# Kernel optimization log

Hardware: AMD Instinct MI355X
Metric: run time of the kernel (lower is better)

The kernel has to match this reference:

```python
"""YOCO-style hybrid decoder trunk: HGRN2 self-decoder layer(s) followed by FoX
forgetting-attention cross-decoder layer(s). The cross-decoder layers share one K/V
(plus per-head forget-gate cumulative sums) computed from the residual stream after
the last HGRN2 layer. Each layer is a single mixer sub-layer with a Mamba-style SiLU
gate path, pre-RMSNorm with adaLN shift/scale/gate from a per-sequence condition c.

Inputs:  x (BATCH, SEQ, D_MODEL), c (BATCH, D_MODEL), stacked per-layer weights.
Output:  (BATCH, SEQ, D_MODEL).
"""
import jax, jax.numpy as jnp
from jax import lax

D_MODEL = 1024
BATCH = 8
SEQ = 4096
DEPTH = 2

EXPAND = 2
WIDTH = EXPAND * D_MODEL
HEAD_DIM = 128
A_HEADS = WIDTH // HEAD_DIM
B_HEADS = WIDTH // HEAD_DIM
N_A = DEPTH // 2
N_B = DEPTH - N_A
CHUNK = 64
Q_BLOCK = 128
EPS = 1e-6


def _rms(x, g):
    xf = x.astype(jnp.float32)
    y = xf * lax.rsqrt(jnp.mean(xf * xf, axis=-1, keepdims=True) + EPS)
    return (y * g.astype(jnp.float32)).astype(x.dtype)


def _ada(c, w, b):
    return jax.nn.silu(c) @ w + b


def _hgrn2(h, w_in, lb, onorm_g, w_out):
    """HGRN2: S_t = diag(f_t) S_{t-1} + (1-f_t)^T i_t, o_t = S_t^T q_t, chunkwise."""
    bsz, s, _ = h.shape
    f32 = jnp.float32
    q, fz, i, g = jnp.split(h @ w_in, 4, axis=-1)
    fz = fz.astype(f32)
    logf = jnp.log(lb + (1.0 - lb) * jax.nn.sigmoid(fz))
    k = (1.0 - lb) * jax.nn.sigmoid(-fz)

    def hc(t):
        return t.reshape(bsz, s // CHUNK, CHUNK, A_HEADS, HEAD_DIM).transpose(0, 3, 1, 2, 4)

    q, k, v, logf = hc(q.astype(f32)), hc(k), hc(i.astype(f32)), hc(logf)
    b = jnp.cumsum(logf, axis=3)
    b_last = b[:, :, :, -1:, :]
    q_dec = q * jnp.exp(b)
    k_in = k * jnp.exp(-b)
    k_st = k * jnp.exp(b_last - b)
    causal = jnp.tril(jnp.ones((CHUNK, CHUNK), dtype=bool))
    att = jnp.where(causal, jnp.einsum('bhnck,bhnsk->bhncs', q_dec, k_in), 0.0)
    o_intra = jnp.einsum('bhncs,bhnsv->bhncv', att, v)

    def step(state, xs):
        qd, ks, vv, dl = xs
        o = jnp.einsum('bhck,bhkv->bhcv', qd, state)
        state = dl[..., None] * state + jnp.einsum('bhck,bhcv->bhkv', ks, vv)
        return state, o

    xs = (jnp.moveaxis(q_dec, 2, 0), jnp.moveaxis(k_st, 2, 0), jnp.moveaxis(v, 2, 0),
          jnp.moveaxis(jnp.exp(b_last[:, :, :, 0, :]), 2, 0))
    s0 = jnp.zeros((bsz, A_HEADS, HEAD_DIM, HEAD_DIM), f32)
    _, o_inter = lax.scan(step, s0, xs)
    o = o_intra + jnp.moveaxis(o_inter, 0, 2)
    o = o.transpose(0, 2, 3, 1, 4).reshape(bsz, s, A_HEADS, HEAD_DIM)
    o = _rms(o, onorm_g.reshape(A_HEADS, HEAD_DIM)).reshape(bsz, s, WIDTH).astype(h.dtype)
    return (o * jax.nn.silu(g)) @ w_out


def _shared_kv(x, c, kv_mod_w, kv_mod_b, kv_norm_g, kv_w, kv_fb, k_norm_g):
    """Key-side quantities shared by every FoX layer: normed K, V, cumulative log forget F."""
    bsz, s, _ = x.shape
    shift, scale = jnp.split(_ada(c, kv_mod_w, kv_mod_b), 2, axis=-1)
    h = _rms(x, kv_norm_g) * (1.0 + scale[:, None]) + shift[:, None]
    proj = h @ kv_w
    k = proj[..., :WIDTH].reshape(bsz, s, B_HEADS, HEAD_DIM)
    v = proj[..., WIDTH:2 * WIDTH].reshape(bsz, s, B_HEADS, HEAD_DIM)
    fl = proj[..., 2 * WIDTH:] + kv_fb
    k = _rms(k, k_norm_g).transpose(0, 2, 1, 3)
    v = v.transpose(0, 2, 1, 3)
    F = jnp.cumsum(jax.nn.log_sigmoid(fl.astype(jnp.float32)), axis=1).transpose(0, 2, 1)
    return k, v, F


def _fox(h, w_in, q_norm_g, w_out, k, v, F):
    """Forgetting attention: logit[t,s] = q_t.k_s/sqrt(d) + F_t - F_s, causal, 128-query blocks."""
    bsz, s, _ = h.shape
    q, g = jnp.split(h @ w_in, 2, axis=-1)
    q = _rms(q.reshape(bsz, s, B_HEADS, HEAD_DIM), q_norm_g).transpose(0, 2, 1, 3)
    scale = HEAD_DIM ** -0.5
    outs = []
    for blk in range(s // Q_BLOCK):
        lo, hi = blk * Q_BLOCK, (blk + 1) * Q_BLOCK
        logits = (jnp.einsum('bhqd,bhkd->bhqk', q[:, :, lo:hi], k[:, :, :hi]).astype(jnp.float32) * scale
                  + (F[:, :, lo:hi, None] - F[:, :, None, :hi]))
        mask = (lo + jnp.arange(Q_BLOCK))[:, None] >= jnp.arange(hi)[None, :]
        p = jax.nn.softmax(jnp.where(mask, logits, -jnp.inf), axis=-1)
        outs.append(jnp.einsum('bhqk,bhkd->bhqd', p.astype(v.dtype), v[:, :, :hi]))
    o = jnp.concatenate(outs, axis=2).transpose(0, 2, 1, 3).reshape(bsz, s, WIDTH)
    return (o * jax.nn.silu(g)) @ w_out


def setup_inputs(seed: int = 0) -> dict:
    key = jax.random.key(seed)
    ks = jax.random.split(key, 20)
    n = jax.random.normal
    D, W = D_MODEL, WIDTH
    return {
        "x": n(ks[0], (BATCH, SEQ, D), jnp.float32),
        "c": n(ks[1], (BATCH, D), jnp.float32),
        "mod_w": n(ks[2], (DEPTH, D, 3 * D), jnp.float32) * (0.3 * D ** -0.5),
        "mod_b": n(ks[3], (DEPTH, 3 * D), jnp.float32) * 0.02,
        "norm_g": 1.0 + 0.02 * n(ks[4], (DEPTH, D), jnp.float32),
        "a_w_in": n(ks[5], (N_A, D, 4 * W), jnp.float32) * D ** -0.5,
        "a_lb_logits": 0.5 * n(ks[6], (N_A + 1, W), jnp.float32),
        "a_onorm_g": 1.0 + 0.02 * n(ks[7], (N_A, W), jnp.float32),
        "a_w_out": n(ks[8], (N_A, W, D), jnp.float32) * W ** -0.5,
        "kv_mod_w": n(ks[9], (D, 2 * D), jnp.float32) * (0.3 * D ** -0.5),
        "kv_mod_b": n(ks[10], (2 * D,), jnp.float32) * 0.02,
        "kv_norm_g": 1.0 + 0.02 * n(ks[11], (D,), jnp.float32),
        "kv_w": n(ks[12], (D, 2 * W + B_HEADS), jnp.float32) * D ** -0.5,
        "kv_fb": 2.0 + 0.5 * n(ks[13], (B_HEADS,), jnp.float32),
        "k_norm_g": 1.0 + 0.02 * n(ks[14], (HEAD_DIM,), jnp.float32),
        "b_w_in": n(ks[15], (N_B, D, 2 * W), jnp.float32) * D ** -0.5,
        "b_q_norm_g": 1.0 + 0.02 * n(ks[16], (N_B, HEAD_DIM), jnp.float32),
        "b_w_out": n(ks[17], (N_B, W, D), jnp.float32) * W ** -0.5,
    }


def reference(x, c, mod_w, mod_b, norm_g, a_w_in, a_lb_logits, a_onorm_g, a_w_out,
              kv_mod_w, kv_mod_b, kv_norm_g, kv_w, kv_fb, k_norm_g,
              b_w_in, b_q_norm_g, b_w_out):
    lb_all = jnp.cumsum(jax.nn.softmax(a_lb_logits.astype(jnp.float32), axis=0), axis=0)
    kv = None
    for l in range(DEPTH):
        shift, scale, gate = jnp.split(_ada(c, mod_w[l], mod_b[l]), 3, axis=-1)
        h = _rms(x, norm_g[l]) * (1.0 + scale[:, None]) + shift[:, None]
        if l < N_A:
            y = _hgrn2(h, a_w_in[l], lb_all[l], a_onorm_g[l], a_w_out[l])
        else:
            if l == N_A:
                kv = _shared_kv(x, c, kv_mod_w, kv_mod_b, kv_norm_g, kv_w, kv_fb, k_norm_g)
            j = l - N_A
            y = _fox(h, b_w_in[j], b_q_norm_g[j], b_w_out[j], *kv)
        x = x + gate[:, None] * y
    return x
```

## Files before the change

### kernel.hip

```cpp
#include <hip/hip_runtime.h>
#include <hip/hip_cooperative_groups.h>
#include <cstdio>
#include <cstdint>
namespace cg = cooperative_groups;

#define LAS __attribute__((address_space(3)))
typedef unsigned short bf16_t;
typedef short bf16x8 __attribute__((ext_vector_type(8)));
typedef short s16x4 __attribute__((ext_vector_type(4)));
typedef float f32x4 __attribute__((ext_vector_type(4)));
typedef float f32x16 __attribute__((ext_vector_type(16)));
typedef unsigned u32x4 __attribute__((ext_vector_type(4)));
typedef unsigned u32x2 __attribute__((ext_vector_type(2)));

constexpr int NB = 8, SEQ = 4096, DM = 1024, WD = 2048, NH = 16, HD = 128, BH = NB * NH, TOK = NB * SEQ;
constexpr float EPS = 1e-6f;
constexpr size_t MiB = 1u << 20;
constexpr size_t WS_R0 = 0, WS_R1 = 128 * MiB, WS_R2 = 256 * MiB, WS_XA = 384 * MiB;
constexpr size_t WS_W1 = 448 * MiB, WS_W2 = 464 * MiB, WS_W3KV = 468 * MiB, WS_W3Q = 476 * MiB, WS_W3G = 480 * MiB, WS_W4 = 484 * MiB;
constexpr size_t WS_SM = 488 * MiB;
constexpr size_t WS_MOD0 = WS_SM, WS_MOD1 = WS_SM + 98304, WS_KVMOD = WS_SM + 196608, WS_LB = WS_SM + 262144, WS_WFL = WS_SM + 270336;
constexpr size_t WS_LSG = WS_SM + 1 * MiB, WS_DL = WS_SM + 4 * MiB;
constexpr int LDS_BYTES = 147456;

__device__ __forceinline__ float bf2f(unsigned short h) { return __uint_as_float(((unsigned)h) << 16); }
typedef float f32x2_t __attribute__((ext_vector_type(2))); typedef __bf16 bf16x2_t __attribute__((ext_vector_type(2)));
__device__ __forceinline__ unsigned cvt_pk_bf16(float lo, float hi) { f32x2_t v = {lo, hi}; bf16x2_t b = __builtin_convertvector(v, bf16x2_t); return __builtin_bit_cast(unsigned, b); }
__device__ __forceinline__ unsigned short f2bf(float f) { return (unsigned short)(cvt_pk_bf16(f, 0.f) & 0xffffu); }
__device__ __forceinline__ float wave_sum(float v) {
#pragma unroll
    for (int o = 1; o < 64; o <<= 1) v += __shfl_xor(v, o);
    return v;
}
__device__ __forceinline__ int otid(int wv) { int t = wv * 64 + (int)__builtin_amdgcn_mbcnt_hi(~0u, __builtin_amdgcn_mbcnt_lo(~0u, 0u)); asm volatile("" : "+v"(t)); return t; }
__device__ __forceinline__ float silu_f(float x) { return x * __builtin_amdgcn_rcpf(1.f + __builtin_amdgcn_exp2f(-1.4426950408889634f * x)); }

namespace pg8 {
constexpr int BM = 256, BK = 64, HALF = 128, HTB = HALF * BK * 2, STAGE_BYTES = 8 * HTB, NXCD = 8, WGM = 8;
__host__ __device__ __forceinline__ int lds_byte(int r, int c) { const int st = (r >> 4) * 2 + (c >> 5), rr = r & 15, cc = c & 31, ob = rr * 64 + cc * 2; return st * 1024 + (ob ^ (((ob >> 9) & 1) << 5)); }
__host__ __device__ __forceinline__ void stage_rc(int b, int& R, int& C) { const int st = b / 1024, sb = b % 1024, swz = sb ^ (((sb >> 9) & 1) << 5); R = (st >> 1) * 16 + swz / 64; C = (st & 1) * 32 + (swz % 64) / 2; }
__host__ __device__ __forceinline__ int perm32(int rho) { const int n = rho >> 4, i = rho & 15; return 8 * (i >> 2) + 4 * n + (i & 3); }

struct Unit { int pm, pn; };
struct Gemm { const bf16_t* A; const bf16_t* Bt; int M, N, K; unsigned lda; size_t hsA, bsA; };

struct StaticOrder {
    int nM, nN, nwg, G, c;
    __device__ void init(int M, int N, int G_, int c_) { nM = M / BM; nN = N / BM; nwg = nM * nN; G = G_; c = c_; }
    __device__ bool next(int i, Unit& u) const {
        const long L = (long)i * G + c; if (L >= nwg) return false;
        int wgid = (int)L; { const int q = nwg / NXCD, r = nwg % NXCD, xcd = wgid % NXCD, off = wgid / NXCD; wgid = (xcd < r ? xcd * (q + 1) : r * (q + 1) + (xcd - r) * q) + off; }
        const int nig = WGM * nN, gid = wgid / nig, fm = gid * WGM, gsz = (nM - fm) < WGM ? (nM - fm) : WGM;
        u.pm = fm + ((wgid % nig) % gsz); u.pn = (wgid % nig) / gsz; return true;
    }
};

struct EpiHead {
    bf16_t* base0; size_t tstride;
    __device__ __forceinline__ void operator()(const f32x4 (&acc)[2][2][4][2], const Unit& u, int wr, int wc, int fr, int fq) const {
        const int b = u.pm >> 4, s0 = (u.pm & 15) * 256 + wr * 64 + fr, t = u.pn >> 3, hd0 = (u.pn & 7) * 2;
        bf16_t* base = base0 + (size_t)t * tstride + wc * 32 + 8 * fq;
#pragma unroll
        for (int ai = 0; ai < 2; ++ai)
#pragma unroll
            for (int m = 0; m < 4; ++m)
#pragma unroll
                for (int bj = 0; bj < 2; ++bj) {
                    const f32x4 v0 = acc[ai][bj][m][0], v1 = acc[ai][bj][m][1];
                    u32x4 w; w.x = cvt_pk_bf16(v0[0], v0[1]); w.y = cvt_pk_bf16(v0[2], v0[3]); w.z = cvt_pk_bf16(v1[0], v1[1]); w.w = cvt_pk_bf16(v1[2], v1[3]);
                    *(u32x4*)(base + ((size_t)(b * 16 + hd0 + bj) * SEQ + s0 + ai * HALF + m * 16) * HD) = w;
                }
    }
};
struct EpiHeadNorm {
    bf16_t* base0; size_t tstride; int nnorm; const float* g; LAS float* xch;
    __device__ __forceinline__ void operator()(const f32x4 (&acc)[2][2][4][2], const Unit& u, int wr, int wc, int fr, int fq) const {
        const int b = u.pm >> 4, s0 = (u.pm & 15) * 256 + wr * 64 + fr, t = u.pn >> 3, hd0 = (u.pn & 7) * 2;
        bf16_t* base = base0 + (size_t)t * tstride + wc * 32 + 8 * fq;
        if (t < nnorm) {
#pragma unroll
            for (int ai = 0; ai < 2; ++ai)
#pragma unroll
                for (int m = 0; m < 4; ++m)
#pragma unroll
                    for (int bj = 0; bj < 2; ++bj) { const f32x4 v0 = acc[ai][bj][m][0], v1 = acc[ai][bj][m][1];
                        float sq = ((v0[0] * v0[0] + v0[1] * v0[1]) + (v0[2] * v0[2] + v0[3] * v0[3])) + ((v1[0] * v1[0] + v1[1] * v1[1]) + (v1[2] * v1[2] + v1[3] * v1[3]));
                        sq += __shfl_xor(sq, 16); sq += __shfl_xor(sq, 32);
                        if (fq == 0) xch[((ai * HALF + wr * 64 + m * 16 + fr) * 2 + bj) * 4 + wc] = sq; }
            asm volatile("s_waitcnt lgkmcnt(0)" ::: "memory"); __builtin_amdgcn_s_barrier(); asm volatile("" ::: "memory");
            const f32x4 g0 = *(const f32x4*)(g + wc * 32 + 8 * fq), g1 = *(const f32x4*)(g + wc * 32 + 8 * fq + 4);
#pragma unroll
            for (int ai = 0; ai < 2; ++ai)
#pragma unroll
                for (int m = 0; m < 4; ++m)
#pragma unroll
                    for (int bj = 0; bj < 2; ++bj) {
                        const f32x4 p = *(const LAS f32x4*)(xch + ((ai * HALF + wr * 64 + m * 16 + fr) * 2 + bj) * 4);
                        const float rs = __builtin_amdgcn_rsqf(((p[0] + p[1]) + (p[2] + p[3])) * (1.f / 128.f) + EPS);
                        const f32x4 v0 = acc[ai][bj][m][0] * g0 * rs, v1 = acc[ai][bj][m][1] * g1 * rs;
                        u32x4 w; w.x = cvt_pk_bf16(v0[0], v0[1]); w.y = cvt_pk_bf16(v0[2], v0[3]); w.z = cvt_pk_bf16(v1[0], v1[1]); w.w = cvt_pk_bf16(v1[2], v1[3]);
                        *(u32x4*)(base + ((size_t)(b * 16 + hd0 + bj) * SEQ + s0 + ai * HALF + m * 16) * HD) = w;
                    }
        } else {
#pragma unroll
            for (int ai = 0; ai < 2; ++ai)
#pragma unroll
                for (int m = 0; m < 4; ++m)
#pragma unroll
                    for (int bj = 0; bj < 2; ++bj) {
                        const f32x4 v0 = acc[ai][bj][m][0], v1 = acc[ai][bj][m][1];
                        u32x4 w; w.x = cvt_pk_bf16(v0[0], v0[1]); w.y = cvt_pk_bf16(v0[2], v0[3]); w.z = cvt_pk_bf16(v1[0], v1[1]); w.w = cvt_pk_bf16(v1[2], v1[3]);
                        *(u32x4*)(base + ((size_t)(b * 16 + hd0 + bj) * SEQ + s0 + ai * HALF + m * 16) * HD) = w;
                    }
        }
    }
};
struct EpiMulSilu {
    bf16_t* X;
    __device__ __forceinline__ void operator()(const f32x4 (&acc)[2][2][4][2], const Unit& u, int wr, int wc, int fr, int fq) const {
        const int b = u.pm >> 4, s0 = (u.pm & 15) * 256 + wr * 64 + fr, hd0 = (u.pn & 7) * 2;
        bf16_t* base = X + wc * 32 + 8 * fq;
        u32x4 pre[2][2];
#define EM_PTR(bt, bj) ((u32x4*)(base + ((size_t)(b * 16 + hd0 + (bj)) * SEQ + s0 + ((bt) >> 2) * HALF + ((bt) & 3) * 16) * HD))
        pre[0][0] = *EM_PTR(0, 0); pre[0][1] = *EM_PTR(0, 1);
#pragma unroll
        for (int bt = 0; bt < 8; ++bt) {
            if (bt + 1 < 8) { pre[(bt + 1) & 1][0] = *EM_PTR(bt + 1, 0); pre[(bt + 1) & 1][1] = *EM_PTR(bt + 1, 1); }
            asm volatile("" ::: "memory");
#pragma unroll
            for (int bj = 0; bj < 2; ++bj) {
                const u32x4 x = pre[bt & 1][bj]; const f32x4 v0 = acc[bt >> 2][bj][bt & 3][0], v1 = acc[bt >> 2][bj][bt & 3][1];
                u32x4 w;
                w.x = cvt_pk_bf16(__uint_as_float(x.x << 16) * silu_f(v0[0]), __uint_as_float(x.x & 0xffff0000u) * silu_f(v0[1]));
                w.y = cvt_pk_bf16(__uint_as_float(x.y << 16) * silu_f(v0[2]), __uint_as_float(x.y & 0xffff0000u) * silu_f(v0[3]));
                w.z = cvt_pk_bf16(__uint_as_float(x.z << 16) * silu_f(v1[0]), __uint_as_float(x.z & 0xffff0000u) * silu_f(v1[1]));
                w.w = cvt_pk_bf16(__uint_as_float(x.w << 16) * silu_f(v1[2]), __uint_as_float(x.w & 0xffff0000u) * silu_f(v1[3]));
                *EM_PTR(bt, bj) = w;
            }
            asm volatile("" ::: "memory");
        }
#undef EM_PTR
    }
};
struct EpiRes {
    const float* base; float* out; const float* gate;
    __device__ __forceinline__ void operator()(const f32x4 (&acc)[2][2][4][2], const Unit& u, int wr, int wc, int fr, int fq) const {
        const int b = u.pm >> 4, row0 = u.pm * BM + wr * 64 + fr, col0 = u.pn * BM + wc * 32 + 8 * fq;
        f32x4 gv[2][2];
#pragma unroll
        for (int bj = 0; bj < 2; ++bj)
#pragma unroll
            for (int n = 0; n < 2; ++n) gv[bj][n] = *(const f32x4*)(gate + (size_t)b * 3072 + col0 + bj * HALF + 4 * n);
        f32x4 pre[2][2][2][2];
#define ER_OFF(bt, mm) ((size_t)(row0 + ((bt) >> 1) * HALF + (2 * ((bt) & 1) + (mm)) * 16) * DM + col0)
#define ER_LOAD(bt, sl) do { _Pragma("unroll") for (int mm = 0; mm < 2; ++mm) _Pragma("unroll") for (int bj = 0; bj < 2; ++bj) _Pragma("unroll") for (int n = 0; n < 2; ++n) \
            pre[sl][mm][bj][n] = *(const f32x4*)(base + ER_OFF(bt, mm) + bj * HALF + 4 * n); } while (0)
        ER_LOAD(0, 0);
#pragma unroll
        for (int bt = 0; bt < 4; ++bt) {
            if (bt + 1 < 4) { if (bt & 1) ER_LOAD(bt + 1, 0); else ER_LOAD(bt + 1, 1); }
            asm volatile("" ::: "memory");
#pragma unroll
            for (int mm = 0; mm < 2; ++mm)
#pragma unroll
                for (int bj = 0; bj < 2; ++bj)
#pragma unroll
                    for (int n = 0; n < 2; ++n)
                        *(f32x4*)(out + ER_OFF(bt, mm) + bj * HALF + 4 * n) = pre[bt & 1][mm][bj][n] + gv[bj][n] * acc[bt >> 1][bj][2 * (bt & 1) + mm][n];
            asm volatile("" ::: "memory");
        }
#undef ER_OFF
#undef ER_LOAD
    }
// ... 397 lines not shown
                v[q][j] = xh * al[j] + be[j];
                o8[64 * j] = (unsigned long long)cvt_pk_bf16(v[q][j].x, v[q][j].y) | ((unsigned long long)cvt_pk_bf16(v[q][j].z, v[q][j].w) << 32); } }
        if (FL) {
            float mine[4] = {0.f, 0.f, 0.f, 0.f};
#pragma unroll 2
            for (int h = 0; h < NH; ++h) { f32x4 w[4];
#pragma unroll
                for (int j = 0; j < 4; ++j) w[j] = *(const f32x4*)(wfl + h * DM + 4 * lane + 256 * j);
#pragma unroll
                for (int q = 0; q < 4; ++q) { float p = 0.f;
#pragma unroll
                    for (int j = 0; j < 4; ++j) p += (v[q][j].x * w[j].x + v[q][j].y * w[j].y) + (v[q][j].z * w[j].z + v[q][j].w * w[j].w);
                    p = wave_sum(p); if (lane == h) mine[q] = p; } }
            if (lane < NH) { const float fbv = fb[lane];
#pragma unroll
                for (int q = 0; q < 4; ++q) { const float z = mine[q] + fbv; const float ls = z < 0.f ? z - log1pf(__expf(z)) : -log1pf(__expf(-z));
                    LS[(size_t)(b * NH + lane) * SEQ + ((m0 + q) & (SEQ - 1))] = ls; } }
        }
    }
}

__device__ __forceinline__ void cumsum_phase(float* LS, int* JLO, const float* kg, const float* qg, char* lds, int wv) {
    const int tid = otid(wv), lane = tid & 63, wave = tid >> 6; float* wtot = (float*)lds; float* gl = (float*)(lds + 1024);
    float mk = fmaxf(fabsf(kg[lane]), fabsf(kg[lane + 64])), mq = fmaxf(fabsf(qg[lane]), fabsf(qg[lane + 64]));
#pragma unroll
    for (int o = 1; o < 64; o <<= 1) { mk = fmaxf(mk, __shfl_xor(mk, o)); mq = fmaxf(mq, __shfl_xor(mq, o)); }
    const float TH = (40.f + 2.f * (1.05f * 128.f * 1.4426950408889634f * 0.08838834764831845f * mk * mq)) / (1.4426950408889634f * 0.08838834764831845f);
    for (int bh = blockIdx.x; bh < BH; bh += gridDim.x) {
        float* p = LS + (size_t)bh * SEQ + tid * 8; f32x4 a = *(f32x4*)p, b = *(f32x4*)(p + 4);
        float v[8] = {a.x, a.y, a.z, a.w, b.x, b.y, b.z, b.w};
#pragma unroll
        for (int i = 1; i < 8; ++i) v[i] += v[i - 1];
        float run = v[7];
#pragma unroll
        for (int o = 1; o < 64; o <<= 1) { const float t = __shfl_up(run, o); if (lane >= o) run += t; }
        if (lane == 63) wtot[wave] = run;
        __syncthreads();
        float off = run - v[7];
        for (int w = 0; w < wave; ++w) off += wtot[w];
        const float k = -11.313708498984761f;
        a = (f32x4){(v[0] + off) * k, (v[1] + off) * k, (v[2] + off) * k, (v[3] + off) * k}; b = (f32x4){(v[4] + off) * k, (v[5] + off) * k, (v[6] + off) * k, (v[7] + off) * k};
        *(f32x4*)p = a; *(f32x4*)(p + 4) = b;
        *(f32x4*)(gl + tid * 8) = a; *(f32x4*)(gl + tid * 8 + 4) = b;
        __syncthreads();
#pragma unroll
        for (int rep = 0; rep < 2; ++rep) { const int qb = wave + 8 * rep, P0 = qb * 256;
            const bool skip = (64 * lane + 63 < P0) && (gl[P0] - gl[64 * lane + 63] > TH);
            const unsigned long long mask = __ballot(skip);
            if (lane == 0) JLO[bh * 16 + qb] = __popcll(mask); }
        __syncthreads();
    }
}

__device__ __forceinline__ void p4_scan(const Args& a, char* lds, int dry, int wv) {
    const int tid = otid(wv), lane = tid & 63, w = tid >> 6, r = lane & 15, gq = lane >> 4, vg = w & 3, kh = w >> 2;
    unsigned char* ws = a.ws;
    bf16_t* R0 = (bf16_t*)(ws + WS_R0); const bf16_t* R1 = (const bf16_t*)(ws + WS_R1); const bf16_t* R2 = (const bf16_t*)(ws + WS_R2);
    const float* LB = (const float*)(ws + WS_LB);
    constexpr int BUF = 45568, O_QD = 0, O_KT = 17408, O_AT = 35840, O_DL = 45056, O_XS = 2 * BUF, O_PART = O_XS + 32768, O_V = O_PART + 2048;
    typedef short v4i16_t __attribute__((ext_vector_type(4)));
    const LAS char* const vtr0 = (const LAS char*)(LAS unsigned char*)(lds) + O_V + (8 * gq + (r >> 2)) * 272 + (32 * vg + 4 * (r & 3)) * 2;
    const int pk0 = 4 * (tid & 31), prg = tid >> 5, pc0 = 4 * prg;
    bf16_t* const tf = (bf16_t*)(lds + O_V);
    for (int bh = blockIdx.x; bh < BH; bh += gridDim.x) {
        const int h = bh & 15;
        const f32x4 og0 = *(const f32x4*)(a.a_onorm_g + h * HD + 32 * vg + 4 * gq), og1 = *(const f32x4*)(a.a_onorm_g + h * HD + 32 * vg + 16 + 4 * gq);
        const f32x4 lbv4 = *(const f32x4*)(LB + h * HD + pk0), om4 = 1.f - lbv4;
        f32x4 st[4][2];
#pragma unroll
        for (int i = 0; i < 4; ++i) { st[i][0] = (f32x4){0.f, 0.f, 0.f, 0.f}; st[i][1] = (f32x4){0.f, 0.f, 0.f, 0.f}; }
        u32x2 sqA[4], sfA[4], sqB[4], sfB[4]; u32x4 svA[2], svB[2]; bf16x8 vb[2][2];
        char* const xs_own = lds + O_XS + w * 4096 + lane * 16; const char* const xs_par = lds + O_XS + (w ^ 4) * 4096 + lane * 16;
        { const u32x4 z = {0u, 0u, 0u, 0u};
#pragma unroll
          for (int f = 0; f < 4; ++f) *(u32x4*)(xs_own + f * 1024) = z; }
#define P4_LOAD(X, n_) do { const size_t blk_ = ((size_t)bh * SEQ + (size_t)(n_) * 64) * HD; \
            _Pragma("unroll") for (int i = 0; i < 4; ++i) { sq##X[i] = *(const u32x2*)(R0 + blk_ + (size_t)(pc0 + i) * HD + pk0); sf##X[i] = *(const u32x2*)(R1 + blk_ + (size_t)(pc0 + i) * HD + pk0); } \
            _Pragma("unroll") for (int rep = 0; rep < 2; ++rep) { const int i = tid + rep * 512; sv##X[rep] = *(const u32x4*)(R2 + blk_ + (size_t)i * 8); } } while (0)
#define P4_WRITE_V(X) do { _Pragma("unroll") for (int rep = 0; rep < 2; ++rep) { const int i = tid + rep * 512; *(u32x4*)(lds + O_V + (i >> 4) * 272 + (i & 15) * 16) = sv##X[rep]; } } while (0)
#define P4_PACK(DST, ksl, vt) do { u32x4 bw_; bw_.x = cvt_pk_bf16(st[2 * (ksl)][vt][0], st[2 * (ksl)][vt][1]); bw_.y = cvt_pk_bf16(st[2 * (ksl)][vt][2], st[2 * (ksl)][vt][3]); \
            bw_.z = cvt_pk_bf16(st[2 * (ksl) + 1][vt][0], st[2 * (ksl) + 1][vt][1]); bw_.w = cvt_pk_bf16(st[2 * (ksl) + 1][vt][2], st[2 * (ksl) + 1][vt][3]); DST = bw_; } while (0)
#define P4_PREP(X, bf_) do { char* B_ = lds + (bf_) * BUF; bf16_t* tq = (bf16_t*)(B_ + O_QD); float* part2 = (float*)(B_ + O_AT); \
              \
            float ee[4][4]; f32x4 kq_[4]; f32x4 run = {1.f, 1.f, 1.f, 1.f}; \
            _Pragma("unroll") for (int i = 0; i < 4; ++i) { const u32x2 wz = sf##X[i]; \
                const f32x4 fz = {__uint_as_float(wz.x << 16), __uint_as_float(wz.x & 0xffff0000u), __uint_as_float(wz.y << 16), __uint_as_float(wz.y & 0xffff0000u)}; \
                _Pragma("unroll") for (int j = 0; j < 4; ++j) { const float sg = __builtin_amdgcn_rcpf(1.f + __expf(-fz[j])); const float f = lbv4[j] + om4[j] * sg; run[j] *= f; ee[i][j] = run[j]; kq_[i][j] = 1.f - f; } } \
            *(f32x4*)(part2 + prg * 128 + pk0) = run; \
            __syncthreads(); \
            _Pragma("unroll") for (int ksl = 0; ksl < 2; ++ksl) _Pragma("unroll") for (int vt = 0; vt < 2; ++vt) { u32x4 t_; P4_PACK(t_, ksl, vt); *(u32x4*)(xs_own + (ksl * 2 + vt) * 1024) = t_; } \
            if (tid < 32) { f32x4 pa_ = {1.f, 1.f, 1.f, 1.f};     \
                _Pragma("unroll") for (int g = 0; g < 16; ++g) { f32x4* pp_ = (f32x4*)(part2 + g * 128 + 4 * tid); const f32x4 pg = *pp_; *pp_ = pa_; pa_ = pa_ * pg; } \
                *(f32x4*)(part2 + 16 * 128 + 4 * tid) = pa_; } \
            __syncthreads(); \
            const f32x4 offp = *(const f32x4*)(part2 + prg * 128 + pk0), totp = *(const f32x4*)(part2 + 16 * 128 + pk0); \
            float ks_[4][4]; \
            _Pragma("unroll") for (int i = 0; i < 4; ++i) { const u32x2 wq = sq##X[i]; \
                const f32x4 qv = {__uint_as_float(wq.x << 16), __uint_as_float(wq.x & 0xffff0000u), __uint_as_float(wq.y << 16), __uint_as_float(wq.y & 0xffff0000u)}; f32x4 qd, ki; \
                  \
                const u32x2 wk = {cvt_pk_bf16(kq_[i][0], kq_[i][1]), cvt_pk_bf16(kq_[i][2], kq_[i][3])}; \
                const f32x4 kv = {__uint_as_float(wk.x << 16), __uint_as_float(wk.x & 0xffff0000u), __uint_as_float(wk.y << 16), __uint_as_float(wk.y & 0xffff0000u)}; \
                _Pragma("unroll") for (int j = 0; j < 4; ++j) { const float ea = offp[j] * ee[i][j]; const float ie = __builtin_amdgcn_rcpf(ea); qd[j] = qv[j] * ea; ki[j] = kv[j] * ie; ks_[j][i] = ki[j] * totp[j]; } \
                u32x2 o1, o2; o1.x = cvt_pk_bf16(qd[0], qd[1]); o1.y = cvt_pk_bf16(qd[2], qd[3]); o2.x = cvt_pk_bf16(ki[0], ki[1]); o2.y = cvt_pk_bf16(ki[2], ki[3]); \
                *(u32x2*)(tq + (pc0 + i) * 136 + pk0) = o1; *(u32x2*)(tf + (pc0 + i) * 136 + pk0) = o2; } \
            _Pragma("unroll") for (int j = 0; j < 4; ++j) { u32x2 wk; wk.x = cvt_pk_bf16(ks_[j][0], ks_[j][1]); wk.y = cvt_pk_bf16(ks_[j][2], ks_[j][3]); *(u32x2*)(B_ + O_KT + (pk0 + j) * 144 + pc0 * 2) = wk; } \
            if (prg == 0) *(f32x4*)(B_ + O_DL + pk0 * 4) = totp; \
            __syncthreads(); \
            { const int mt = w >> 1, nt0 = (w & 1) * 2; f32x4 acc2[2] = {{0.f, 0.f, 0.f, 0.f}, {0.f, 0.f, 0.f, 0.f}}; \
              _Pragma("unroll") for (int ks = 0; ks < 4; ++ks) { const bf16x8 Aq = *(const bf16x8*)(tq + (16 * mt + r) * 136 + ks * 32 + gq * 8); \
                  _Pragma("unroll") for (int j = 0; j < 2; ++j) { const bf16x8 Bk = *(const bf16x8*)(tf + (16 * (nt0 + j) + r) * 136 + ks * 32 + gq * 8); \
                      acc2[j] = __builtin_amdgcn_mfma_f32_16x16x32_bf16(Bk, Aq, acc2[j], 0, 0, 0); } }     \
              char* ap = B_ + O_AT; \
              __syncthreads();     \
              _Pragma("unroll") for (int j = 0; j < 2; ++j) { const int c = 16 * mt + r, s0_ = 16 * (nt0 + j) + 4 * gq; \
                  u32x2 wa; wa.x = cvt_pk_bf16(s0_ <= c ? acc2[j][0] : 0.f, s0_ + 1 <= c ? acc2[j][1] : 0.f); wa.y = cvt_pk_bf16(s0_ + 2 <= c ? acc2[j][2] : 0.f, s0_ + 3 <= c ? acc2[j][3] : 0.f); \
                  *(u32x2*)(ap + c * 144 + s0_ * 2) = wa; } } \
            P4_WRITE_V(X); \
            __syncthreads(); } while (0)
#define P4_STEP(n_, CUR, X, Y) do { const char* B = lds + (CUR) * BUF; \
            _Pragma("unroll") for (int vt = 0; vt < 2; ++vt) _Pragma("unroll") for (int cs = 0; cs < 2; ++cs) { \
                const v4i16_t lo_ = __builtin_amdgcn_ds_read_tr16_b64_v4i16((LAS v4i16_t*)(vtr0 + cs * 32 * 272 + vt * 32)); \
                const v4i16_t hi_ = __builtin_amdgcn_ds_read_tr16_b64_v4i16((LAS v4i16_t*)(vtr0 + cs * 32 * 272 + vt * 32 + 4 * 272)); \
                vb[vt][cs] = (bf16x8){lo_[0], lo_[1], lo_[2], lo_[3], hi_[0], hi_[1], hi_[2], hi_[3]}; } \
            P4_LOAD(X, ((n_) + 2 < 64) ? (n_) + 2 : 63); \
            f32x4 oo[2][2]; \
            _Pragma("unroll") for (int ml = 0; ml < 2; ++ml) { oo[ml][0] = (f32x4){0.f, 0.f, 0.f, 0.f}; oo[ml][1] = (f32x4){0.f, 0.f, 0.f, 0.f}; \
                _Pragma("unroll") for (int ks = 0; ks < 2; ++ks) { const bf16x8 Bq = *(const bf16x8*)(B + O_AT + (32 * kh + 16 * ml + r) * 144 + ks * 64 + gq * 16); \
                    _Pragma("unroll") for (int vt = 0; vt < 2; ++vt) oo[ml][vt] = __builtin_amdgcn_mfma_f32_16x16x32_bf16(vb[vt][ks], Bq, oo[ml][vt], 0, 0, 0); } } \
            _Pragma("unroll") for (int hf = 0; hf < 2; ++hf) _Pragma("unroll") for (int ksl = 0; ksl < 2; ++ksl) { const int ksg = 2 * (hf == 0 ? kh : 1 - kh) + ksl; u32x4 sf_[2]; \
                _Pragma("unroll") for (int vt = 0; vt < 2; ++vt) sf_[vt] = *(const u32x4*)((hf == 0 ? (const char*)xs_own : xs_par) + (ksl * 2 + vt) * 1024); \
                _Pragma("unroll") for (int ml = 0; ml < 2; ++ml) { const char* qa = B + O_QD + (32 * kh + 16 * ml + r) * 272 + ksg * 64 + gq * 8; \
                    const u32x2 a0 = *(const u32x2*)qa, a1 = *(const u32x2*)(qa + 32); const u32x4 aw = {a0.x, a0.y, a1.x, a1.y}; \
                    _Pragma("unroll") for (int vt = 0; vt < 2; ++vt) oo[ml][vt] = __builtin_amdgcn_mfma_f32_16x16x32_bf16(__builtin_bit_cast(bf16x8, sf_[vt]), __builtin_bit_cast(bf16x8, aw), oo[ml][vt], 0, 0, 0); } } \
            float* part = (float*)(lds + O_PART) + (CUR) * 256; \
            _Pragma("unroll") for (int ml = 0; ml < 2; ++ml) { float s_ = 0.f; \
                _Pragma("unroll") for (int vt = 0; vt < 2; ++vt) s_ += (oo[ml][vt][0] * oo[ml][vt][0] + oo[ml][vt][1] * oo[ml][vt][1]) + (oo[ml][vt][2] * oo[ml][vt][2] + oo[ml][vt][3] * oo[ml][vt][3]); \
                s_ += __shfl_xor(s_, 16); s_ += __shfl_xor(s_, 32); if (gq == 0) part[(32 * kh + 16 * ml + r) * 4 + vg] = s_; } \
            _Pragma("unroll") for (int i = 0; i < 4; ++i) { const f32x4 dlv = *(const f32x4*)(B + O_DL + (64 * kh + 16 * i + 4 * gq) * 4); st[i][0] = st[i][0] * dlv; st[i][1] = st[i][1] * dlv; \
                _Pragma("unroll") for (int cs = 0; cs < 2; ++cs) { const bf16x8 A = *(const bf16x8*)(B + O_KT + (64 * kh + 16 * i + r) * 144 + cs * 64 + gq * 16); \
                    _Pragma("unroll") for (int vt = 0; vt < 2; ++vt) st[i][vt] = __builtin_amdgcn_mfma_f32_16x16x32_bf16(A, vb[vt][cs], st[i][vt], 0, 0, 0); } } \
            P4_PREP(Y, (CUR) ^ 1); \
            { bf16_t* op = R0 + ((size_t)bh * SEQ + (size_t)(n_) * 64) * HD + 32 * vg + 4 * gq; \
              _Pragma("unroll") for (int ml = 0; ml < 2; ++ml) { const int c = 32 * kh + 16 * ml + r; const f32x4 p0 = *(const f32x4*)(part + c * 4); \
                const float rs = __builtin_amdgcn_rsqf(((p0.x + p0.y) + (p0.z + p0.w)) * (1.f / HD) + EPS); \
                const f32x4 ov0 = oo[ml][0] * og0 * rs, ov1 = oo[ml][1] * og1 * rs; u32x2 pk0, pk1; pk0.x = cvt_pk_bf16(ov0[0], ov0[1]); pk0.y = cvt_pk_bf16(ov0[2], ov0[3]); pk1.x = cvt_pk_bf16(ov1[0], ov1[1]); pk1.y = cvt_pk_bf16(ov1[2], ov1[3]); \
                if (!dry) { *(u32x2*)(op + (size_t)c * HD) = pk0; *(u32x2*)(op + (size_t)c * HD + 16) = pk1; } else asm volatile("" :: "v"(pk0), "v"(pk1)); } } } while (0)
        P4_LOAD(A, 0); P4_LOAD(B, 1);
        __syncthreads();
        P4_PREP(A, 0);
        for (int n = 0; n < 64; n += 2) { P4_STEP(n, 0, A, B); P4_STEP(n + 1, 1, B, A); }
        __syncthreads();
#undef P4_LOAD
#undef P4_WRITE_V
#undef P4_PREP
#undef P4_PACK
#undef P4_STEP
    }
}

#define XB_TMO      128
#define XB_XCNT(j)  (256  + 64 * (j))
#define XB_XSUB(j)  (1280 + 64 * (j))
#define XB_XGEN(j)  (2304 + 64 * (j))
#define XB_TOP      3328
#define XB_TOPGEN   3392
#define XCD_BAR_WORDS 3456
#define XB_SPIN_CAP (1u << 22)
__device__ __forceinline__ unsigned xb_ld(unsigned* p)              { return __hip_atomic_load(p, __ATOMIC_RELAXED, __HIP_MEMORY_SCOPE_AGENT); }
__device__ __forceinline__ unsigned xb_add(unsigned* p, unsigned v) { return __hip_atomic_fetch_add(p, v, __ATOMIC_RELAXED, __HIP_MEMORY_SCOPE_AGENT); }
__device__ __forceinline__ unsigned xb_xcc_id() { return (unsigned)__builtin_amdgcn_s_getreg((3 << 11) | 20) & 0xFu; }
#define XB_SPIN(cond, bar) do { unsigned _sp = 0; while (cond) { __builtin_amdgcn_s_sleep(1); \
    if ((++_sp & 255u) == 0u) { if (xb_ld(&(bar)[XB_TMO])) break; if (_sp > XB_SPIN_CAP) { atomicAdd(&(bar)[XB_TMO], 1u); break; } } } } while (0)
struct XcdBarrier { unsigned* bar; unsigned x; volatile LAS unsigned* st; };
__device__ __forceinline__ XcdBarrier xcd_barrier_post(unsigned* bar, volatile LAS unsigned* st) {
    XcdBarrier b; b.bar = bar; b.x = xb_xcc_id(); b.st = st;
    if (threadIdx.x == 0) (void)xb_add(&bar[XB_XCNT(b.x)], 1u);
    return b;
}
__device__ __forceinline__ void xcd_barrier_complete(unsigned* bar, unsigned x, unsigned& nloc, unsigned& nx) {
    const unsigned G = gridDim.x * gridDim.y * gridDim.z;
    unsigned sum, cnt, mine, sp = 0u;
    for (;;) {
        sum = 0u; cnt = 0u; mine = 0u;
#pragma unroll
        for (unsigned j = 0; j < 16; ++j) { const unsigned c = xb_ld(&bar[XB_XCNT(j)]); sum += c; cnt += (c > 0u) ? 1u : 0u; mine = (j == x) ? c : mine; }
        if (sum == G) break;
        __builtin_amdgcn_s_sleep(1);
        if ((++sp & 255u) == 0u) { if (xb_ld(&bar[XB_TMO])) break; if (sp > XB_SPIN_CAP) { atomicAdd(&bar[XB_TMO], 1u); break; } }
    }
    nloc = mine > 0u ? mine : 1u; nx = cnt > 0u ? cnt : 1u;
}
__device__ __forceinline__ void xcd_barrier(unsigned* bar_, volatile LAS unsigned* st_, int wv) {
    const int tid0 = otid(wv);
    asm volatile("" : "+s"(bar_));
    XcdBarrier b; b.bar = bar_; b.st = st_; b.x = 0;
    asm volatile("s_waitcnt vmcnt(0)" ::: "memory");
    __syncthreads();
    if (tid0 == 0) {
        unsigned* bar = b.bar; b.x = xb_xcc_id();
        __builtin_amdgcn_s_waitcnt(0);
        unsigned nloc = b.st[0], nx = b.st[1];
        if (nloc == 0u) { xcd_barrier_complete(bar, b.x, nloc, nx); b.st[0] = nloc; b.st[1] = nx; }
        const unsigned old = xb_add(&bar[XB_XSUB(b.x)], 1u);
        const unsigned gen = old / nloc;
        if (old + 1u == (gen + 1u) * nloc) {
            __builtin_amdgcn_fence(__ATOMIC_RELEASE, "agent");
            asm volatile("s_waitcnt vmcnt(0)" ::: "memory");
            const unsigned og = xb_add(&bar[XB_TOP], 1u);
            const unsigned tg = og / nx;
            if (og + 1u == (tg + 1u) * nx) xb_add(&bar[XB_TOPGEN], 1u);
            else XB_SPIN(xb_ld(&bar[XB_TOPGEN]) == tg, bar);
            __builtin_amdgcn_fence(__ATOMIC_ACQUIRE, "agent");
            xb_add(&bar[XB_XGEN(b.x)], 1u);
            asm volatile("s_waitcnt vmcnt(0)" ::: "memory");
        } else {
            XB_SPIN(xb_ld(&bar[XB_XGEN(b.x)]) == gen, bar);
            __builtin_amdgcn_fence(__ATOMIC_ACQUIRE, "agent");
            asm volatile("s_waitcnt vmcnt(0)" ::: "memory");
        }
    }
    __syncthreads();
}

__global__ void __launch_bounds__(512, 2) yoco_fwd(Args a) {
    extern __shared__ __attribute__((aligned(16))) unsigned char lds_raw[];
    char* lds = (char*)lds_raw; LAS unsigned char* ldsl = (LAS unsigned char*)lds_raw;
    cg::grid_group grid = cg::this_grid();
    const int wv = __builtin_amdgcn_readfirstlane((int)threadIdx.x >> 6);
    unsigned char* ws = a.ws;
    bf16_t* R0 = (bf16_t*)(ws + WS_R0); bf16_t* R1 = (bf16_t*)(ws + WS_R1); bf16_t* R2 = (bf16_t*)(ws + WS_R2);
    bf16_t* XA = (bf16_t*)(ws + WS_XA); bf16_t* H0 = (bf16_t*)a.out;
    const float* MOD0 = (const float*)(ws + WS_MOD0); const float* MOD1 = (const float*)(ws + WS_MOD1); const float* KVMOD = (const float*)(ws + WS_KVMOD);
    float* LSG = (float*)(ws + WS_LSG);
    const int G = gridDim.x, c = blockIdx.x;
    constexpr size_t TS = 64 * MiB;

    unsigned* barw = (unsigned*)(ws + WS_SM + 786432);
    volatile LAS unsigned* bst = (volatile LAS unsigned*)(ldsl + 143360);
    if (threadIdx.x == 0) { bst[0] = 0u; bst[1] = 0u; }
    if (a.one == 0) grid.sync();
    (void)xcd_barrier_post(barw, bst);
#define GSYNC() xcd_barrier((unsigned*)(a.ws + WS_SM + 786432), (volatile LAS unsigned*)(ldsl + 143360), wv)
    p0_prologue(a, lds, wv);
    GSYNC();
    norm_phase<false, false>(a.x, a.norm_g, MOD0, MOD0 + 1024, 3072, H0, nullptr, nullptr, nullptr, 0, nullptr, nullptr, nullptr, nullptr, lds, wv);
    GSYNC();
    { pg8::Gemm g{H0, (const bf16_t*)(ws + WS_W1), TOK, 6144, DM, 2048u, 256, (size_t)4096 * 2048}; pg8::StaticOrder S; S.init(TOK, 6144, G, c);
      pg8::EpiHead E{R0, TS}; pg8::gemm_phase(ldsl, g, S, E, wv);
    }
    GSYNC();
    p4_scan(a, lds, 0, wv);
    GSYNC();
    { pg8::Gemm g{H0, (const bf16_t*)(ws + WS_W1) + (size_t)6144 * DM, TOK, 2048, DM, 2048u, 256, (size_t)4096 * 2048}; pg8::StaticOrder S; S.init(TOK, 2048, G, c);
      pg8::EpiMulSilu E{R0}; pg8::gemm_phase(ldsl, g, S, E, wv); }
    GSYNC();
    { pg8::Gemm g{R0, (const bf16_t*)(ws + WS_W2), TOK, DM, WD, 256u, (size_t)SEQ * 256, (size_t)16 * SEQ * 256}; pg8::StaticOrder S; S.init(TOK, DM, G, c);
      pg8::EpiRes E{a.x, a.out, MOD0 + 2048}; pg8::gemm_phase(ldsl, g, S, E, wv);
    }
    GSYNC();
    norm_phase<true, true>(a.out, a.kv_norm_g, KVMOD, KVMOD + 1024, 2048, R0, a.norm_g + DM, MOD1, MOD1 + 1024, 3072, XA, (const float*)(ws + WS_WFL), a.kv_fb, LSG, lds, wv);
    GSYNC();
    cumsum_phase(LSG, (int*)(ws + WS_SM + 802816), a.k_norm_g, a.b_q_norm_g, lds, wv);
    { pg8::Gemm g{R0, (const bf16_t*)(ws + WS_W3KV), TOK, 4096, DM, 2048u, 256, (size_t)4096 * 2048}; pg8::StaticOrder S; S.init(TOK, 4096, G, c);
      pg8::EpiHeadNorm E{R1, TS, 1, a.k_norm_g, (LAS float*)(ldsl + 131072)}; pg8::gemm_phase(ldsl, g, S, E, wv);
    }
    GSYNC();
    { pg8::Gemm g{XA, (const bf16_t*)(ws + WS_W3Q), TOK, 2048, DM, 2048u, 256, (size_t)4096 * 2048}; pg8::StaticOrder S; S.init(TOK, 2048, G, c);
      pg8::EpiHeadNorm E{R0, TS, 1, a.b_q_norm_g, (LAS float*)(ldsl + 131072)}; pg8::gemm_phase(ldsl, g, S, E, wv); }
    GSYNC();
    att::phase(lds, R0, R1, R2, LSG, (const int*)(ws + WS_SM + 802816), R0, (bf16_t*)(ws + WS_SM + 716800), 2048, wv);
    GSYNC();
    { pg8::Gemm g{XA, (const bf16_t*)(ws + WS_W3G), TOK, 2048, DM, 2048u, 256, (size_t)4096 * 2048}; pg8::StaticOrder S; S.init(TOK, 2048, G, c);
      pg8::EpiMulSilu E{R0}; pg8::gemm_phase(ldsl, g, S, E, wv); }
    GSYNC();
    { pg8::Gemm g{R0, (const bf16_t*)(ws + WS_W4), TOK, DM, WD, 256u, (size_t)SEQ * 256, (size_t)16 * SEQ * 256}; pg8::StaticOrder S; S.init(TOK, DM, G, c);
      pg8::EpiRes E{a.out, a.out, MOD1 + 2048}; pg8::gemm_phase(ldsl, g, S, E, wv); }
}

extern "C" void kernel_launch(void* const* d_in, const int* in_sizes, int n_in, void* d_out, int out_size, void* d_ws, size_t ws_size, hipStream_t stream) {
    static int grid = 0;
    if (grid == 0) {
        int dev = 0, cus = 0, per_cu = 0;
        hipGetDevice(&dev); hipDeviceGetAttribute(&cus, hipDeviceAttributeMultiprocessorCount, dev);
        hipFuncSetAttribute((const void*)yoco_fwd, hipFuncAttributeMaxDynamicSharedMemorySize, LDS_BYTES);
        hipOccupancyMaxActiveBlocksPerMultiprocessor(&per_cu, (const void*)yoco_fwd, 512, LDS_BYTES);
        (void)hipGetLastError();
        if (cus <= 0) cus = 256;
        grid = cus;
        if (per_cu < 1) fprintf(stderr, "kernel_launch: occupancy query reports %d blocks/CU\n", per_cu);
        if (ws_size < 512 * MiB) fprintf(stderr, "kernel_launch: workspace too small (%zu)\n", ws_size);
    }
    if (hipMemsetAsync((char*)d_ws + WS_SM + 786432, 0, 16384, stream) != hipSuccess) fprintf(stderr, "kernel_launch: memset of barrier words failed\n");
    Args a{};
    const float** pp = (const float**)&a;
    for (int i = 0; i < 18; ++i) pp[i] = (const float*)d_in[i];
    a.out = (float*)d_out; a.ws = (unsigned char*)d_ws; a.one = 1;
    void* args[] = {&a};
    hipError_t e = hipLaunchCooperativeKernel((const void*)yoco_fwd, dim3(grid), dim3(512), args, LDS_BYTES, stream);
    if (e != hipSuccess) fprintf(stderr, "cooperative launch failed: %s (grid %d)\n", hipGetErrorString(e), grid);
}
```

Measured before the change: 2.081 ms.

## Overlap HGRN2 chunk scan with gate GEMM via per-head progress flags

On a 256-CU grid, half the workgroups now run the HGRN2 chunkwise scan while the other half run the gate-projection GEMM concurrently. Fine-grained progress counters per (batch, head) are published by the scan after each chunk, and the GEMM's SiLU-multiply epilogue spin-waits on them before reading the scan output. The remaining GEMM tiles run after a grid sync. This removes a full grid barrier and the serialization between scan and GEMM, at the cost of spin-waiting, extra waitcnt fences, atomic stores for the scan output, and a larger memset for the flags.

Measured after the change: 2.052 ms. No clear change (-1.4%).

```diff
diff --git a/kernel.hip b/kernel.hip
--- a/kernel.hip
+++ b/kernel.hip
@@ -55,6 +55,15 @@
     }
 };
 
+struct EarlyOrder {
+    int e;
+    __device__ bool next(int i, Unit& u) const { if (i >= 6) return false; const int uu = i * 128 + e, rp = uu >> 6, idx = uu & 63; u.pm = (idx >> 3) * 16 + rp; u.pn = idx & 7; return true; }
+};
+struct RestOrder {
+    int c;
+    __device__ bool next(int i, Unit& u) const { if (i >= 1) return false; const int rp = 12 + (c >> 6), idx = c & 63; u.pm = (idx >> 3) * 16 + rp; u.pn = idx & 7; return true; }
+};
+
 struct EpiHead {
     bf16_t* base0; size_t tstride;
     __device__ __forceinline__ void operator()(const f32x4 (&acc)[2][2][4][2], const Unit& u, int wr, int wc, int fr, int fq) const {
@@ -119,6 +128,36 @@
     bf16_t* X;
     __device__ __forceinline__ void operator()(const f32x4 (&acc)[2][2][4][2], const Unit& u, int wr, int wc, int fr, int fq) const {
         const int b = u.pm >> 4, s0 = (u.pm & 15) * 256 + wr * 64 + fr, hd0 = (u.pn & 7) * 2;
+        bf16_t* base = X + wc * 32 + 8 * fq;
+        u32x4 pre[2][2];
+#define EM_PTR(bt, bj) ((u32x4*)(base + ((size_t)(b * 16 + hd0 + (bj)) * SEQ + s0 + ((bt) >> 2) * HALF + ((bt) & 3) * 16) * HD))
+        pre[0][0] = *EM_PTR(0, 0); pre[0][1] = *EM_PTR(0, 1);
+#pragma unroll
+        for (int bt = 0; bt < 8; ++bt) {
+            if (bt + 1 < 8) { pre[(bt + 1) & 1][0] = *EM_PTR(bt + 1, 0); pre[(bt + 1) & 1][1] = *EM_PTR(bt + 1, 1); }
+            asm volatile("" ::: "memory");
+#pragma unroll
+            for (int bj = 0; bj < 2; ++bj) {
+                const u32x4 x = pre[bt & 1][bj]; const f32x4 v0 = acc[bt >> 2][bj][bt & 3][0], v1 = acc[bt >> 2][bj][bt & 3][1];
+                u32x4 w;
+                w.x = cvt_pk_bf16(__uint_as_float(x.x << 16) * silu_f(v0[0]), __uint_as_float(x.x & 0xffff0000u) * silu_f(v0[1]));
+                w.y = cvt_pk_bf16(__uint_as_float(x.y << 16) * silu_f(v0[2]), __uint_as_float(x.y & 0xffff0000u) * silu_f(v0[3]));
+                w.z = cvt_pk_bf16(__uint_as_float(x.z << 16) * silu_f(v1[0]), __uint_as_float(x.z & 0xffff0000u) * silu_f(v1[1]));
+                w.w = cvt_pk_bf16(__uint_as_float(x.w << 16) * silu_f(v1[2]), __uint_as_float(x.w & 0xffff0000u) * silu_f(v1[3]));
+                *EM_PTR(bt, bj) = w;
+            }
+            asm volatile("" ::: "memory");
+        }
+#undef EM_PTR
+    }
+};
+struct EpiMulSiluWait {
+    bf16_t* X; unsigned* prog;
+    __device__ __forceinline__ void operator()(const f32x4 (&acc)[2][2][4][2], const Unit& u, int wr, int wc, int fr, int fq) const {
+        const int b = u.pm >> 4, s0 = (u.pm & 15) * 256 + wr * 64 + fr, hd0 = (u.pn & 7) * 2;
+        { const unsigned need = 4u * (unsigned)(u.pm & 15) + 4u; unsigned* p0 = prog + (b * 16 + hd0) * 16; unsigned* p1 = p0 + 16; unsigned sp = 0;
+          while ((__hip_atomic_load(p0, __ATOMIC_RELAXED, __HIP_MEMORY_SCOPE_AGENT) < need || __hip_atomic_load(p1, __ATOMIC_RELAXED, __HIP_MEMORY_SCOPE_AGENT) < need) && ++sp < (1u << 22)) __builtin_amdgcn_s_sleep(8);
+          __builtin_amdgcn_fence(__ATOMIC_ACQUIRE, "agent"); asm volatile("s_waitcnt vmcnt(0)" ::: "memory"); }
         bf16_t* base = X + wc * 32 + 8 * fq;
         u32x4 pre[2][2];
 #define EM_PTR(bt, bj) ((u32x4*)(base + ((size_t)(b * 16 + hd0 + (bj)) * SEQ + s0 + ((bt) >> 2) * HALF + ((bt) & 3) * 16) * HD))
@@ -622,7 +661,7 @@
     }
 }
 
-__device__ __forceinline__ void p4_scan(const Args& a, char* lds, int dry, int wv) {
+__device__ __forceinline__ void p4_scan(const Args& a, char* lds, int dry, int wv, unsigned* prog) {
     const int tid = otid(wv), lane = tid & 63, w = tid >> 6, r = lane & 15, gq = lane >> 4, vg = w & 3, kh = w >> 2;
     unsigned char* ws = a.ws;
     bf16_t* R0 = (bf16_t*)(ws + WS_R0); const bf16_t* R1 = (const bf16_t*)(ws + WS_R1); const bf16_t* R2 = (const bf16_t*)(ws + WS_R2);
@@ -650,14 +689,16 @@
 #define P4_WRITE_V(X) do { _Pragma("unroll") for (int rep = 0; rep < 2; ++rep) { const int i = tid + rep * 512; *(u32x4*)(lds + O_V + (i >> 4) * 272 + (i & 15) * 16) = sv##X[rep]; } } while (0)
 #define P4_PACK(DST, ksl, vt) do { u32x4 bw_; bw_.x = cvt_pk_bf16(st[2 * (ksl)][vt][0], st[2 * (ksl)][vt][1]); bw_.y = cvt_pk_bf16(st[2 * (ksl)][vt][2], st[2 * (ksl)][vt][3]); \
             bw_.z = cvt_pk_bf16(st[2 * (ksl) + 1][vt][0], st[2 * (ksl) + 1][vt][1]); bw_.w = cvt_pk_bf16(st[2 * (ksl) + 1][vt][2], st[2 * (ksl) + 1][vt][3]); DST = bw_; } while (0)
-#define P4_PREP(X, bf_) do { char* B_ = lds + (bf_) * BUF; bf16_t* tq = (bf16_t*)(B_ + O_QD); float* part2 = (float*)(B_ + O_AT); \
+#define P4_PREP(X, bf_, PUB) do { char* B_ = lds + (bf_) * BUF; bf16_t* tq = (bf16_t*)(B_ + O_QD); float* part2 = (float*)(B_ + O_AT); \
               \
             float ee[4][4]; f32x4 kq_[4]; f32x4 run = {1.f, 1.f, 1.f, 1.f}; \
             _Pragma("unroll") for (int i = 0; i < 4; ++i) { const u32x2 wz = sf##X[i]; \
                 const f32x4 fz = {__uint_as_float(wz.x << 16), __uint_as_float(wz.x & 0xffff0000u), __uint_as_float(wz.y << 16), __uint_as_float(wz.y & 0xffff0000u)}; \
                 _Pragma("unroll") for (int j = 0; j < 4; ++j) { const float sg = __builtin_amdgcn_rcpf(1.f + __expf(-fz[j])); const float f = lbv4[j] + om4[j] * sg; run[j] *= f; ee[i][j] = run[j]; kq_[i][j] = 1.f - f; } } \
             *(f32x4*)(part2 + prg * 128 + pk0) = run; \
+            asm volatile("s_waitcnt vmcnt(0)" ::: "memory");     \
             __syncthreads(); \
+            if ((PUB) > 0 && tid == 0) __hip_atomic_store(prog + bh * 16, (unsigned)(PUB), __ATOMIC_RELAXED, __HIP_MEMORY_SCOPE_AGENT); \
             _Pragma("unroll") for (int ksl = 0; ksl < 2; ++ksl) _Pragma("unroll") for (int vt = 0; vt < 2; ++vt) { u32x4 t_; P4_PACK(t_, ksl, vt); *(u32x4*)(xs_own + (ksl * 2 + vt) * 1024) = t_; } \
             if (tid < 32) { f32x4 pa_ = {1.f, 1.f, 1.f, 1.f};     \
                 _Pragma("unroll") for (int g = 0; g < 16; ++g) { f32x4* pp_ = (f32x4*)(part2 + g * 128 + 4 * tid); const f32x4 pg = *pp_; *pp_ = pa_; pa_ = pa_ * pg; } \
@@ -709,17 +750,20 @@
             _Pragma("unroll") for (int i = 0; i < 4; ++i) { const f32x4 dlv = *(const f32x4*)(B + O_DL + (64 * kh + 16 * i + 4 * gq) * 4); st[i][0] = st[i][0] * dlv; st[i][1] = st[i][1] * dlv; \
                 _Pragma("unroll") for (int cs = 0; cs < 2; ++cs) { const bf16x8 A = *(const bf16x8*)(B + O_KT + (64 * kh + 16 * i + r) * 144 + cs * 64 + gq * 16); \
                     _Pragma("unroll") for (int vt = 0; vt < 2; ++vt) st[i][vt] = __builtin_amdgcn_mfma_f32_16x16x32_bf16(A, vb[vt][cs], st[i][vt], 0, 0, 0); } } \
-            P4_PREP(Y, (CUR) ^ 1); \
+            P4_PREP(Y, (CUR) ^ 1, (n_)); \
             { bf16_t* op = R0 + ((size_t)bh * SEQ + (size_t)(n_) * 64) * HD + 32 * vg + 4 * gq; \
               _Pragma("unroll") for (int ml = 0; ml < 2; ++ml) { const int c = 32 * kh + 16 * ml + r; const f32x4 p0 = *(const f32x4*)(part + c * 4); \
                 const float rs = __builtin_amdgcn_rsqf(((p0.x + p0.y) + (p0.z + p0.w)) * (1.f / HD) + EPS); \
                 const f32x4 ov0 = oo[ml][0] * og0 * rs, ov1 = oo[ml][1] * og1 * rs; u32x2 pk0, pk1; pk0.x = cvt_pk_bf16(ov0[0], ov0[1]); pk0.y = cvt_pk_bf16(ov0[2], ov0[3]); pk1.x = cvt_pk_bf16(ov1[0], ov1[1]); pk1.y = cvt_pk_bf16(ov1[2], ov1[3]); \
-                if (!dry) { *(u32x2*)(op + (size_t)c * HD) = pk0; *(u32x2*)(op + (size_t)c * HD + 16) = pk1; } else asm volatile("" :: "v"(pk0), "v"(pk1)); } } } while (0)
+                if (!dry) { __hip_atomic_store((unsigned long long*)(op + (size_t)c * HD), __builtin_bit_cast(unsigned long long, pk0), __ATOMIC_RELAXED, __HIP_MEMORY_SCOPE_AGENT); \
+                            __hip_atomic_store((unsigned long long*)(op + (size_t)c * HD + 16), __builtin_bit_cast(unsigned long long, pk1), __ATOMIC_RELAXED, __HIP_MEMORY_SCOPE_AGENT); } else asm volatile("" :: "v"(pk0), "v"(pk1)); } } } while (0)
         P4_LOAD(A, 0); P4_LOAD(B, 1);
         __syncthreads();
-        P4_PREP(A, 0);
+        P4_PREP(A, 0, 0);
         for (int n = 0; n < 64; n += 2) { P4_STEP(n, 0, A, B); P4_STEP(n + 1, 1, B, A); }
+        asm volatile("s_waitcnt vmcnt(0)" ::: "memory");
         __syncthreads();
+        if (tid == 0) __hip_atomic_store(prog + bh * 16, 64u, __ATOMIC_RELAXED, __HIP_MEMORY_SCOPE_AGENT);
 #undef P4_LOAD
 #undef P4_WRITE_V
 #undef P4_PREP
@@ -819,10 +863,18 @@
       pg8::EpiHead E{R0, TS}; pg8::gemm_phase(ldsl, g, S, E, wv);
     }
     GSYNC();
-    p4_scan(a, lds, 0, wv);
-    GSYNC();
-    { pg8::Gemm g{H0, (const bf16_t*)(ws + WS_W1) + (size_t)6144 * DM, TOK, 2048, DM, 2048u, 256, (size_t)4096 * 2048}; pg8::StaticOrder S; S.init(TOK, 2048, G, c);
-      pg8::EpiMulSilu E{R0}; pg8::gemm_phase(ldsl, g, S, E, wv); }
+    unsigned* prog = (unsigned*)(ws + WS_SM + 819200);
+    { pg8::Gemm g{H0, (const bf16_t*)(ws + WS_W1) + (size_t)6144 * DM, TOK, 2048, DM, 2048u, 256, (size_t)4096 * 2048};
+      if (G == 256) {
+          if (c < 128) p4_scan(a, lds, 0, wv, prog);
+          else { pg8::EarlyOrder S{c - 128}; pg8::EpiMulSiluWait E{R0, prog}; pg8::gemm_phase(ldsl, g, S, E, wv); }
+          GSYNC();
+          { pg8::RestOrder S{c}; pg8::EpiMulSilu E{R0}; pg8::gemm_phase(ldsl, g, S, E, wv); }
+      } else {
+          p4_scan(a, lds, 0, wv, prog);
+          GSYNC();
+          { pg8::StaticOrder S; S.init(TOK, 2048, G, c); pg8::EpiMulSilu E{R0}; pg8::gemm_phase(ldsl, g, S, E, wv); }
+      } }
     GSYNC();
     { pg8::Gemm g{R0, (const bf16_t*)(ws + WS_W2), TOK, DM, WD, 256u, (size_t)SEQ * 256, (size_t)16 * SEQ * 256}; pg8::StaticOrder S; S.init(TOK, DM, G, c);
       pg8::EpiRes E{a.x, a.out, MOD0 + 2048}; pg8::gemm_phase(ldsl, g, S, E, wv);
@@ -860,7 +912,7 @@
         if (per_cu < 1) fprintf(stderr, "kernel_launch: occupancy query reports %d blocks/CU\n", per_cu);
         if (ws_size < 512 * MiB) fprintf(stderr, "kernel_launch: workspace too small (%zu)\n", ws_size);
     }
-    if (hipMemsetAsync((char*)d_ws + WS_SM + 786432, 0, 16384, stream) != hipSuccess) fprintf(stderr, "kernel_launch: memset of barrier words failed\n");
+    if (hipMemsetAsync((char*)d_ws + WS_SM + 786432, 0, 40960, stream) != hipSuccess) fprintf(stderr, "kernel_launch: memset of barrier words failed\n");
     Args a{};
     const float** pp = (const float**)&a;
     for (int i = 0; i < 18; ++i) pp[i] = (const float*)d_in[i];
```
